# Performance work log

Measured on AMD Instinct MI355X. Metric: run time of the kernel, lower is better.

Reference implementation:

```python
import jax, jax.numpy as jnp
from jax import lax
import numpy as np

D_MODEL = 1024
BATCH = 8
SEQ = 8192
DEPTH = 2

CTX_LEN = 256
GRID_W = 64
W_BRANCH = 512
N_BRANCH = 3
CHUNK = 128
A_GROUPS = 4
A_GW = W_BRANCH // A_GROUPS
B_BLOCKS = 8
B_BW = W_BRANCH // B_BLOCKS
CONV_W = 4
CONV_PAD_L = 2
LRU_C = 8.0
C_HEADS = 8
C_HD = W_BRANCH // C_HEADS
WIN_R = 8
WIN_C = 16
ROPE_BASE = 10000.0
IN_SPLITS = (W_BRANCH,) * 9 + (N_BRANCH * D_MODEL,)
N_IN = 9 * W_BRANCH + N_BRANCH * D_MODEL
ALPHA = (2 * DEPTH) ** 0.25
BETA = (8 * DEPTH) ** -0.25
LN_EPS = 1e-5


def layer_norm(x, g, b):
    xf = x.astype(jnp.float32)
    mu = jnp.mean(xf, -1, keepdims=True)
    var = jnp.mean(jnp.square(xf - mu), -1, keepdims=True)
    y = (xf - mu) * lax.rsqrt(var + LN_EPS) * g.astype(jnp.float32) + b.astype(jnp.float32)
    return y.astype(x.dtype)


def split_cols(z):
    idx = [int(i) for i in np.cumsum(IN_SPLITS)[:-1]]
    return jnp.split(z, idx, axis=-1)


def heads(z):
    return z.reshape(*z.shape[:-1], C_HEADS, C_HD)


def chunk_sgu(u, v, ln_g, ln_b, w_s, b_s):
    bsz, L, _ = v.shape
    v = layer_norm(v, ln_g, ln_b).reshape(bsz, L // CHUNK, CHUNK, A_GROUPS, A_GW)
    v = jnp.einsum("gpq,bnqgc->bnpgc", w_s, v) + b_s.T[:, :, None]
    return u * v.reshape(bsz, L, W_BRANCH)


def depthwise_conv_centred(x, w, b):
    L = x.shape[1]
    xp = jnp.pad(x, ((0, 0), (CONV_PAD_L, CONV_W - 1 - CONV_PAD_L), (0, 0)))
    return b + sum(xp[:, j:j + L] * w[j] for j in range(CONV_W))


def rglru_coeffs(x, wa, ba, wx, bx, lam):
    bsz, L, _ = x.shape
    xb = x.reshape(bsz, L, B_BLOCKS, B_BW)
    r = jax.nn.sigmoid(jnp.einsum("blhi,hij->blhj", xb, wa).reshape(bsz, L, W_BRANCH) + ba)
    i = jax.nn.sigmoid(jnp.einsum("blhi,hij->blhj", xb, wx).reshape(bsz, L, W_BRANCH) + bx)
    log_a = -LRU_C * r.astype(jnp.float32) * jax.nn.softplus(-lam.astype(jnp.float32))
    a = jnp.exp(log_a)
    b = jnp.sqrt(-jnp.expm1(2.0 * log_a)) * (i * x).astype(jnp.float32)
    return a, b


def linear_scan(a, b, h0, reverse):
    idx = -1 if reverse else 0
    b = b.at[:, idx].add(a[:, idx] * h0)

    def combine(left, right):
        al, bl = left
        ar, br = right
        return ar * al, ar * bl + br

    _, h = lax.associative_scan(combine, (a, b), reverse=reverse, axis=1)
    return h


def rglru_bidir(x_lat, x_ctx, conv_w, conv_b, wa, ba, wx, bx, lam, with_ctx):
    xl = depthwise_conv_centred(x_lat, conv_w, conv_b)
    xc = depthwise_conv_centred(x_ctx, conv_w, conv_b)
    h0 = jnp.zeros((x_lat.shape[0], W_BRANCH), jnp.float32)
    ys_lat, ys_ctx = [], []
    for d, rev in enumerate((False, True)):
        a_c, b_c = rglru_coeffs(xc, wa[d], ba[d], wx[d], bx[d], lam[d])
        h_c = linear_scan(a_c, b_c, h0, rev)
        h_fin = h_c[:, 0] if rev else h_c[:, -1]
        a_l, b_l = rglru_coeffs(xl, wa[d], ba[d], wx[d], bx[d], lam[d])
        ys_lat.append(linear_scan(a_l, b_l, h_fin, rev))
        if with_ctx:
            ys_ctx.append(h_c)
    y_lat = (ys_lat[0] + ys_lat[1]).astype(x_lat.dtype)
    y_ctx = (ys_ctx[0] + ys_ctx[1]).astype(x_ctx.dtype) if with_ctx else None
    return y_lat, y_ctx


def rope_2d(x, rows, cols):
    half = C_HD // 2
    quarter = half // 2
    inv_freq = ROPE_BASE ** (-jnp.arange(quarter, dtype=jnp.float32) / quarter)

    def rotate(xa, p):
        ang = p.astype(jnp.float32)[:, None] * inv_freq
        cos = jnp.cos(ang)[None, :, None, :]
        sin = jnp.sin(ang)[None, :, None, :]
        xa = xa.astype(jnp.float32)
        x1, x2 = xa[..., :quarter], xa[..., quarter:]
        return jnp.concatenate([x1 * cos - x2 * sin, x1 * sin + x2 * cos], -1)

    out = jnp.concatenate([rotate(x[..., :half], rows), rotate(x[..., half:], cols)], -1)
    return out.astype(x.dtype)


def neighbourhood_attention(q, k, v, k_ctx, v_ctx, rpb):
    bsz, L, nh, hd = q.shape
    rows = L // GRID_W
    wr = min(WIN_R, rows)
    scale = hd ** -0.5
    qg = q.reshape(bsz, rows, GRID_W, nh, hd)
    kg = k.reshape(bsz, rows, GRID_W, nh, hd)
    vg = v.reshape(bsz, rows, GRID_W, nh, hd)
    qc = jnp.arange(GRID_W)
    c0 = jnp.clip(qc - WIN_C // 2, 0, GRID_W - WIN_C)
    col_idx = c0[:, None] + jnp.arange(WIN_C)[None, :]
    col_bias_idx = col_idx - qc[:, None] + (WIN_C - 1)

    def row_block(r):
        r0 = jnp.clip(r - wr // 2, 0, rows - wr)
        k_rows = lax.dynamic_slice_in_dim(kg, r0, wr, axis=1)
        v_rows = lax.dynamic_slice_in_dim(vg, r0, wr, axis=1)
        k_win = k_rows[:, :, col_idx]
        v_win = v_rows[:, :, col_idx]
        q_r = lax.dynamic_index_in_dim(qg, r, axis=1, keepdims=False)
        s_loc = jnp.einsum("bqhd,bsqchd->bhqsc", q_r, k_win).astype(jnp.float32) * scale
        row_off = r0 + jnp.arange(wr) - r + (WIN_R - 1)
        bias = rpb[:, row_off[None, :, None], col_bias_idx[:, None, :]]
        s_loc = s_loc + bias[None].astype(jnp.float32)
        s_ctx = jnp.einsum("bqhd,bkhd->bhqk", q_r, k_ctx).astype(jnp.float32) * scale
        s = jnp.concatenate([s_loc.reshape(bsz, nh, GRID_W, wr * WIN_C), s_ctx], -1)
        p = jax.nn.softmax(s, -1).astype(v.dtype)
        p_loc = p[..., :wr * WIN_C].reshape(bsz, nh, GRID_W, wr, WIN_C)
        p_ctx = p[..., wr * WIN_C:]
        return (jnp.einsum("bhqsc,bsqchd->bqhd", p_loc, v_win)
                + jnp.einsum("bhqk,bkhd->bqhd", p_ctx, v_ctx))

    out = lax.map(row_block, jnp.arange(rows))
    return out.transpose(1, 0, 2, 3, 4).reshape(bsz, L, nh * hd)


def context_attention(q, k, v):
    s = jnp.einsum("bqhd,bkhd->bhqk", q, k).astype(jnp.float32) * C_HD ** -0.5
    p = jax.nn.softmax(s, -1).astype(v.dtype)
    o = jnp.einsum("bhqk,bkhd->bqhd", p, v)
    return o.reshape(*o.shape[:2], W_BRANCH)


def merge_project(x, ys, g_m, gate, w_br, w_out, ln_g, ln_b):
    g = jax.nn.sigmoid(g_m)
    m = sum(g[..., n * D_MODEL:(n + 1) * D_MODEL] * (ys[n] @ w_br[n]) for n in range(N_BRANCH))
    return layer_norm(ALPHA * x + gate * (m @ w_out), ln_g, ln_b)


def setup_inputs(seed: int = 0) -> dict:
    key = jax.random.key(seed)
    ks = jax.random.split(key, 32)
    f32 = jnp.float32
    nrm = lambda k, shape, s: (jax.random.normal(k, shape, f32) * s).astype(f32)
    a0 = jax.random.uniform(ks[20], (DEPTH, 2, W_BRANCH), f32, minval=0.9, maxval=0.999)
    a_base = a0 ** (1.0 / LRU_C)
    lam = jnp.log(a_base) - jnp.log1p(-a_base)
    return {
        "x": nrm(ks[0], (BATCH, SEQ, D_MODEL), 1.0),
        "c": nrm(ks[1], (BATCH, D_MODEL), 1.0),
        "ctx": nrm(ks[2], (BATCH, CTX_LEN, D_MODEL), 1.0),
        "c_ctx": nrm(ks[3], (D_MODEL,), 1.0),
        "w_ada": nrm(ks[4], (DEPTH, D_MODEL, 3 * D_MODEL), 0.3 * D_MODEL ** -0.5),
        "b_ada": nrm(ks[5], (DEPTH, 3 * D_MODEL), 0.02),
        "w_in": nrm(ks[6], (DEPTH, D_MODEL, N_IN), D_MODEL ** -0.5),
        "b_in": nrm(ks[7], (DEPTH, N_IN), 0.02),
        "sgu_ln_g": 1.0 + nrm(ks[8], (DEPTH, W_BRANCH), 0.02),
        "sgu_ln_b": nrm(ks[9], (DEPTH, W_BRANCH), 0.02),
        "w_s": nrm(ks[10], (DEPTH, A_GROUPS, CHUNK, CHUNK), CHUNK ** -0.5),
        "b_s": 1.0 + nrm(ks[11], (DEPTH, A_GROUPS, CHUNK), 0.1),
        "conv_w": nrm(ks[12], (DEPTH, CONV_W, W_BRANCH), CONV_W ** -0.5),
        "conv_b": nrm(ks[13], (DEPTH, W_BRANCH), 0.02),
        "lru_wa": nrm(ks[14], (DEPTH, 2, B_BLOCKS, B_BW, B_BW), B_BW ** -0.5),
        "lru_ba": nrm(ks[15], (DEPTH, 2, W_BRANCH), 0.02),
        "lru_wx": nrm(ks[16], (DEPTH, 2, B_BLOCKS, B_BW, B_BW), B_BW ** -0.5),
        "lru_bx": nrm(ks[17], (DEPTH, 2, W_BRANCH), 0.02),
        "lru_lam": lam.astype(f32),
        "rpb": nrm(ks[18], (DEPTH, C_HEADS, 2 * WIN_R - 1, 2 * WIN_C - 1), 0.1),
        "w_br": nrm(ks[19], (DEPTH, N_BRANCH, W_BRANCH, D_MODEL), BETA * W_BRANCH ** -0.5),
        "w_out": nrm(ks[21], (DEPTH, D_MODEL, D_MODEL), BETA * D_MODEL ** -0.5),
        "ln_g": 1.0 + nrm(ks[22], (DEPTH, D_MODEL), 0.02),
        "ln_b": nrm(ks[23], (DEPTH, D_MODEL), 0.02),
    }


def reference(x, c, ctx, c_ctx, w_ada, b_ada, w_in, b_in, sgu_ln_g, sgu_ln_b, w_s, b_s,
              conv_w, conv_b, lru_wa, lru_ba, lru_wx, lru_bx, lru_lam, rpb, w_br, w_out,
              ln_g, ln_b):
    L = x.shape[1]
    pos = jnp.arange(L)
    rows_pos, cols_pos = pos // GRID_W, pos % GRID_W
    xc = ctx
    sc = jax.nn.silu(c)
    scc = jax.nn.silu(c_ctx)
    gelu = lambda t: jax.nn.gelu(t, approximate=False)
    for l in range(DEPTH):
        with_ctx = l < DEPTH - 1
        shift, scale, gate = jnp.split(sc @ w_ada[l] + b_ada[l], 3, axis=-1)
        shift_c, scale_c, gate_c = jnp.split(scc @ w_ada[l] + b_ada[l], 3, axis=-1)
        u = x * (1.0 + scale[:, None]) + shift[:, None]
        uc = xc * (1.0 + scale_c) + shift_c
        a_u, a_v, a_g, b_x, b_g, c_q, c_k, c_v, c_g, g_m = split_cols(u @ w_in[l] + b_in[l])
        a_uc, a_vc, a_gc, b_xc, b_gc, c_qc, c_kc, c_vc, c_gc, g_mc = split_cols(uc @ w_in[l] + b_in[l])

        y_a = chunk_sgu(gelu(a_u), gelu(a_v), sgu_ln_g[l], sgu_ln_b[l], w_s[l], b_s[l]) * jax.nn.silu(a_g)
        y_b, y_bc = rglru_bidir(b_x, b_xc, conv_w[l], conv_b[l], lru_wa[l], lru_ba[l],
                                lru_wx[l], lru_bx[l], lru_lam[l], with_ctx)
        y_b = y_b * jax.nn.silu(b_g)
        q = rope_2d(heads(c_q), rows_pos, cols_pos)
        k = rope_2d(heads(c_k), rows_pos, cols_pos)
        k_ctx, v_ctx = heads(c_kc), heads(c_vc)
        y_c = neighbourhood_attention(q, k, heads(c_v), k_ctx, v_ctx, rpb[l]) * jax.nn.silu(c_g)

        x_new = merge_project(x, (y_a, y_b, y_c), g_m, gate[:, None], w_br[l], w_out[l], ln_g[l], ln_b[l])
        if with_ctx:
            y_ac = chunk_sgu(gelu(a_uc), gelu(a_vc), sgu_ln_g[l], sgu_ln_b[l], w_s[l], b_s[l]) * jax.nn.silu(a_gc)
            y_bc = y_bc * jax.nn.silu(b_gc)
            y_cc = context_attention(heads(c_qc), k_ctx, v_ctx) * jax.nn.silu(c_gc)
            xc = merge_project(xc, (y_ac, y_bc, y_cc), g_mc, gate_c, w_br[l], w_out[l], ln_g[l], ln_b[l])
        x = x_new
    return x
```

## Files before the change

### kernel.hip

```cpp
#include <hip/hip_runtime.h>
#include <hip/hip_cooperative_groups.h>
#include <cstdio>
namespace cg = cooperative_groups;


typedef unsigned short u16;
using bf16x8 = __attribute__((ext_vector_type(8))) short;
using f32x16 = __attribute__((ext_vector_type(16))) float;
#define DI __device__ __forceinline__
#define MFMA(a, b, c) __builtin_amdgcn_mfma_f32_32x32x16_bf16((a), (b), (c), 0, 0, 0)

constexpr int T_LAT = 65536;
constexpr int T_CTX = 2048;
constexpr int NTOK = T_LAT + T_CTX;
constexpr int DM = 1024;
constexpr int NIN = 7680;
constexpr int ZC = 4096;
constexpr int NTHREADS = 512;
constexpr int LDS_BYTES = 163840;
constexpr float ALPHA_DN = 1.4142135623730951f;

constexpr size_t OFF_WTIN = 0;
constexpr size_t OFF_WTBR = OFF_WTIN + 2ull * 7680 * 1024 * 2;
constexpr size_t OFF_WTOUT = OFF_WTBR + 2ull * 3 * 1024 * 512 * 2;
constexpr size_t OFF_LRUW = OFF_WTOUT + 2ull * 1024 * 1024 * 2;
constexpr size_t OFF_WSB = OFF_LRUW + 2ull * 2 * 2 * 8 * 4096 * 2;
constexpr size_t OFF_BIASP = OFF_WSB + 2ull * 4 * 128 * 128 * 2;
constexpr size_t OFF_MOD = OFF_BIASP + 65536;
constexpr size_t OFF_ROPE = OFF_MOD + 262144;
constexpr size_t OFF_AGG = OFF_ROPE + 16384;
constexpr size_t AGG_HALF = 528ull * 2 * 512 * 4;
constexpr size_t OFF_U = OFF_AGG + 2 * AGG_HALF;
constexpr size_t OFF_M = OFF_U + (size_t)NTOK * 1024 * 2;
constexpr size_t OFF_Z = OFF_M + (size_t)NTOK * 1024 * 2;
constexpr size_t OFF_VTL = OFF_Z + (size_t)NTOK * ZC * 2;
constexpr size_t OFF_VTC = OFF_VTL + 8ull * 512 * 8192 * 2;
constexpr size_t OFF_GS = OFF_VTC + 8ull * 512 * 256 * 2;
constexpr size_t OFF_RCTX = OFF_GS + 256ull * 256 * 256 * 2;
constexpr size_t OFF_BAR = OFF_RCTX + (size_t)T_CTX * 1024 * 4;
constexpr size_t WS_END = OFF_BAR + 256;

struct Params {
  const float *x, *c, *ctx, *c_ctx, *w_ada, *b_ada, *w_in, *b_in, *sgu_ln_g, *sgu_ln_b, *w_s, *b_s,
      *conv_w, *conv_b, *lru_wa, *lru_ba, *lru_wx, *lru_bx, *lru_lam, *rpb, *w_br, *w_out, *ln_g, *ln_b;
  float* out;
  char* ws;
};

DI unsigned pk2(float a, float b) {
  typedef __bf16 bf2 __attribute__((ext_vector_type(2)));
  typedef float f2 __attribute__((ext_vector_type(2)));
  f2 v = {a, b};
  bf2 r = __builtin_convertvector(v, bf2);
  return __builtin_bit_cast(unsigned, r);
}
DI u16 f2bf(float a) { return (u16)(pk2(a, 0.f) & 0xffffu); }
DI float bflo(unsigned v) { return __uint_as_float(v << 16); }
DI float bfhi(unsigned v) { return __uint_as_float(v & 0xffff0000u); }
DI float bf2f(u16 v) { return __uint_as_float(((unsigned)v) << 16); }
DI int thr() { int t = threadIdx.x; asm volatile("" : "+v"(t)); return t; }
DI int crow(int i, int hh) { return (i & 3) + 8 * (i >> 2) + 4 * hh; }
DI float sigmoidf_(float x) { return __builtin_amdgcn_rcpf(1.f + __expf(-x)); }
DI float siluf_(float x) { return x * __builtin_amdgcn_rcpf(1.f + __expf(-x)); }
DI float geluf_(float x) { return 0.5f * x * (1.f + erff(x * 0.70710678118654752f)); }
DI float gelu_as_(float v) {
  const float av = fabsf(v), t = __builtin_amdgcn_rcpf(av * 0.2316418882f + 1.0f);
  float q = t * 0.5307027145f + (-0.7265760135f); q = q * t + 0.7107068705f; q = q * t + (-0.142248368f); q = q * t + 0.127414796f; q = q * t;
  const float e = __builtin_amdgcn_exp2f((v * v) * (-0.72134752044f));
  const float m = v * (q * e);
  return v < 0.f ? m : v - m;
}

DI void gload16_asm(bf16x8& d, const void* p) { asm volatile("global_load_dwordx4 %0, %1, off" : "=v"(d) : "v"(p) : "memory"); }
DI void vm_wait0_4(bf16x8& a, bf16x8& b, bf16x8& c, bf16x8& d) {
  asm volatile("s_waitcnt vmcnt(0)" : "+v"(a), "+v"(b), "+v"(c), "+v"(d) : : "memory");
}

template <int WGP, int WGQ, int WP, int WQ, int BK>
DI void gemm_core(f32x16 (&acc)[WP][WQ], const u16* __restrict__ Pg, int ldp, const u16* __restrict__ Qg, int ldq,
                  int K, char* lds) {
  constexpr int BP = WGP * WP * 32, BQ = WGQ * WQ * 32, CPR = BK / 8, ROWB = BK * 2;
  constexpr int RPL = 16 / CPR, RPP = NTHREADS / CPR;
  constexpr int NPP = BP / RPP, NQP = (BQ + RPP - 1) / RPP;
  constexpr bool QPART = (BQ % RPP) != 0;
  constexpr int STG = (BP + NQP * RPP) * ROWB;
  static_assert(BP % RPP == 0, "BP");
  static_assert(!QPART || NQP == 1, "QPART");
  static_assert(2 * STG <= LDS_BYTES, "LDS");
  const int tid = thr(), lane = tid & 63, wave = tid >> 6, n = lane & 31, hh = lane >> 5;
  const int wp = wave / WGQ, wq = wave % WGQ;
  const int lrow = tid / CPR, ccl = tid % CPR;
  const int ccg = ccl ^ ((lrow / RPL) % CPR);
  const int lrowq = QPART ? (lrow % BQ) : lrow;
  const unsigned voffP = (unsigned)(lrow * ldp + ccg * 8) * 2u, voffQ = (unsigned)(lrowq * ldq + ccg * 8) * 2u;
  const char* Pb = (const char*)Pg;
  const char* Qb = (const char*)Qg;
#define GC_STAGE(kt_, buf_)                                                                                  \
  {                                                                                                          \
    const int ko_ = (kt_) * BK * 2;                                                                          \
    char* nb_ = lds + (buf_) * STG + tid * 16;                                                               \
    _Pragma("unroll") for (int i = 0; i < NPP; ++i)                                                          \
        __builtin_amdgcn_global_load_lds((const unsigned*)(Pb + ((size_t)i * RPP * ldp * 2 + ko_) + voffP), \
// ... 570 lines not shown
    asm volatile("s_waitcnt vmcnt(0)" : "+v"(sgr[0]), "+v"(sgr[1]), "+v"(sgr[2]), "+v"(sgr[3]), "+v"(sgr[4]), "+v"(sgr[5]), "+v"(sgr[6]), "+v"(sgr[7]),
                 "+v"(sgr[8]), "+v"(sgr[9]), "+v"(sgr[10]), "+v"(sgr[11]), "+v"(sgr[12]), "+v"(sgr[13]), "+v"(sgr[14]), "+v"(sgr[15]) : : "memory");
    if (DIR == 1)
      asm volatile("" : "+v"(oldr[0]), "+v"(oldr[1]), "+v"(oldr[2]), "+v"(oldr[3]), "+v"(oldr[4]), "+v"(oldr[5]), "+v"(oldr[6]), "+v"(oldr[7]),
                   "+v"(oldr[8]), "+v"(oldr[9]), "+v"(oldr[10]), "+v"(oldr[11]), "+v"(oldr[12]), "+v"(oldr[13]), "+v"(oldr[14]), "+v"(oldr[15]) : : "memory");
#pragma unroll
    for (int i = 0; i < 16; ++i) {
      u16* zr = zc + (size_t)((i & 3) + 8 * (i >> 2)) * ZC;
      const float sg = __uint_as_float(sgr[i] << 16);
      if (DIR == 0) {
        zr[1 * 512] = f2bf(B[i] * sg);
        zr[2 * 512] = f2bf(A[i] * sg);
      } else {
        const float old = __uint_as_float(oldr[i] << 16);
        zr[1 * 512] = f2bf(old + B[i] * sg);
        zr[4 * 512] = f2bf(A[i] * sg);
      }
    }
  }
  if (hh == 0) {
    float* aggA = (float*)(p.ws + OFF_AGG);
    float* aggH = (float*)(p.ws + OFF_AGG + AGG_HALF);
    aggA[(size_t)(tile * 2 + DIR) * 512 + ch] = Cp;
    aggH[(size_t)(tile * 2 + DIR) * 512 + ch] = Ch;
  }
}

DI void lru_tile(const Params& p, int l, int tile, char* lds) {
  constexpr int XS = 520;
  u16* xs = (u16*)lds;
  const u16* zall = (const u16*)(p.ws + OFF_Z);
  const int tid = thr();
  int seqbase, pos0, seqlen;
  if (tile < 512) { seqbase = (tile >> 6) * 8192; pos0 = (tile & 63) * 128; seqlen = 8192; }
  else { int j = tile - 512; seqbase = T_LAT + (j >> 1) * 256; pos0 = (j & 1) * 128; seqlen = 256; }
  {
    const int c0 = (tid & 63) * 8, t0 = (tid >> 6) * 16;
    float cw[4][8], cb[8];
#pragma unroll
    for (int e = 0; e < 8; ++e) {
      cb[e] = p.conv_b[l * 512 + c0 + e];
#pragma unroll
      for (int j = 0; j < 4; ++j) cw[j][e] = p.conv_w[(l * 4 + j) * 512 + c0 + e];
    }
    float r0[8], r1[8], r2[8], r3[8];
    auto ldrow = [&](int pos, float (&r)[8]) {
      if (pos >= 0 && pos < seqlen) {
        uint4 raw = *(const uint4*)(zall + (size_t)(seqbase + pos) * ZC + 3 * 512 + c0);
        r[0] = bflo(raw.x); r[1] = bfhi(raw.x); r[2] = bflo(raw.y); r[3] = bfhi(raw.y);
        r[4] = bflo(raw.z); r[5] = bfhi(raw.z); r[6] = bflo(raw.w); r[7] = bfhi(raw.w);
      } else {
#pragma unroll
        for (int e = 0; e < 8; ++e) r[e] = 0.f;
      }
    };
    ldrow(pos0 + t0 - 2, r0);
    ldrow(pos0 + t0 - 1, r1);
    ldrow(pos0 + t0, r2);
#pragma unroll
    for (int i = 0; i < 16; ++i) {
      ldrow(pos0 + t0 + i + 1, r3);
      float o[8];
#pragma unroll
      for (int e = 0; e < 8; ++e) o[e] = cb[e] + cw[0][e] * r0[e] + cw[1][e] * r1[e] + cw[2][e] * r2[e] + cw[3][e] * r3[e];
      *(uint4*)(xs + (t0 + i) * XS + c0) = make_uint4(pk2(o[0], o[1]), pk2(o[2], o[3]), pk2(o[4], o[5]), pk2(o[6], o[7]));
#pragma unroll
      for (int e = 0; e < 8; ++e) { r0[e] = r1[e]; r1[e] = r2[e]; r2[e] = r3[e]; }
    }
  }
  __syncthreads();
  {
    const int lane = tid & 63, h = tid >> 6;
    u16* z = (u16*)(p.ws + OFF_Z) + (size_t)tile * 128 * ZC;
    const u16* lruw = (const u16*)(p.ws + OFF_LRUW);
    for (int ct = 0; ct < 2; ++ct) lru_unit<0>(p, l, tile, h, ct, xs, z, lruw, lane);
    for (int ct = 0; ct < 2; ++ct) lru_unit<1>(p, l, tile, h, ct, xs, z, lruw, lane);
  }
  __syncthreads();
}

DI void attn_item(const Params& p, int l, int item, char* lds) {
  float* rpbs = (float*)lds;
  const int tid = thr(), lane = tid & 63, h = tid >> 6, n = lane & 31, hh = lane >> 5;
  for (int i = tid; i < 8 * 465; i += NTHREADS) rpbs[i] = p.rpb[(size_t)l * 8 * 465 + i] * 1.4426950408889634f;
  __syncthreads();
  u16* z = (u16*)(p.ws + OFF_Z);
  const u16* vtl = (const u16*)(p.ws + OFF_VTL);
  const u16* vtc = (const u16*)(p.ws + OFF_VTC);
  const bool latent = item < 1024;
  int b, r = 0, qbase, r0 = 0;
  if (latent) { b = item >> 7; r = item & 127; qbase = b * 8192 + r * 64; r0 = min(max(r - 4, 0), 120); }
  else { int j = item - 1024; b = j >> 2; qbase = T_LAT + b * 256 + (j & 3) * 64; }
  const int nsteps = latent ? 12 : 4;
  const float* rp = rpbs + h * 465;
  {
    char* qlds = lds + 16384 + h * 8192 + lane * 16;
    char* kst = lds + 81920 + h * 9728;
    char* vst = kst + 4608;
#pragma unroll
    for (int t = 0; t < 2; ++t)
#pragma unroll
      for (int ks = 0; ks < 4; ++ks)
        *(bf16x8*)(qlds + t * 4096 + ks * 1024) = *(const bf16x8*)(z + (size_t)(qbase + t * 32 + n) * ZC + 5 * 512 + h * 64 + ks * 16 + hh * 8);
    f32x16 O[2][2];
#pragma unroll
    for (int t = 0; t < 2; ++t)
#pragma unroll
      for (int i = 0; i < 16; ++i) { O[t][0][i] = 0.f; O[t][1][i] = 0.f; }
    float m[2] = {-1e30f, -1e30f}, lsum[2] = {0.f, 0.f};
    int qcs[2]; unsigned long long vmask[2];
#pragma unroll
    for (int t = 0; t < 2; ++t) { qcs[t] = t * 32 + n; const int c0 = min(max(qcs[t] - 8, 0), 48); vmask[t] = 0xFFFFull << c0; }
    const int krow0 = lane >> 3, kch = lane & 7, vrow0 = lane >> 2, vch = lane & 3;
    bf16x8 R[8];
    auto issue = [&](int st) {
      int kt0, koff, vld;
      const u16* vb;
      if (st < 8) { kt0 = T_LAT + b * 256 + st * 32; vb = vtc + (size_t)(b * 512 + h * 64) * 256; koff = st * 32; vld = 256; }
      else { const int kr = r0 + ((st - 8) >> 1), half = (st - 8) & 1; kt0 = b * 8192 + kr * 64 + half * 32;
             vb = vtl + (size_t)(b * 512 + h * 64) * 8192; koff = kr * 64 + half * 32; vld = 8192; }
#pragma unroll
      for (int i = 0; i < 4; ++i) {
        const int row = krow0 + 8 * i;
        const int key = (row & 19) | ((row & 4) << 1) | ((row & 8) >> 1);
        gload16_asm(R[i], z + (size_t)(kt0 + key) * ZC + 6 * 512 + h * 64 + kch * 8);
      }
#pragma unroll
      for (int i = 0; i < 4; ++i) gload16_asm(R[4 + i], vb + (size_t)(vrow0 + 16 * i) * vld + koff + vch * 8);
    };
    auto commit = [&]() {
      vm_wait0_4(R[0], R[1], R[2], R[3]);
      vm_wait0_4(R[4], R[5], R[6], R[7]);
      asm volatile("" ::: "memory");
#pragma unroll
      for (int i = 0; i < 4; ++i) *(bf16x8*)(kst + (krow0 + 8 * i) * 144 + kch * 16) = R[i];
#pragma unroll
      for (int i = 0; i < 4; ++i) *(bf16x8*)(vst + (vrow0 + 16 * i) * 80 + vch * 16) = R[4 + i];
      asm volatile("s_waitcnt lgkmcnt(0)" ::: "memory");
    };
    const int ns32 = nsteps * 2;
    issue(0);
    commit();
    for (int st = 0; st < ns32; ++st) {
      if (st + 1 < ns32) issue(st + 1);
      bf16x8 Ku[4], Vu[4];
#pragma unroll
      for (int ks = 0; ks < 4; ++ks) Ku[ks] = *(const bf16x8*)(kst + n * 144 + (ks * 2 + hh) * 16);
#pragma unroll
      for (int s2 = 0; s2 < 2; ++s2)
#pragma unroll
        for (int dt = 0; dt < 2; ++dt) Vu[s2 * 2 + dt] = *(const bf16x8*)(vst + (dt * 32 + n) * 80 + (s2 * 2 + hh) * 16);
#pragma unroll
      for (int t = 0; t < 2; ++t) {
        f32x16 S;
#pragma unroll
        for (int i = 0; i < 16; ++i) S[i] = 0.f;
#pragma unroll
        for (int ks = 0; ks < 4; ++ks) S = MFMA(Ku[ks], *(const bf16x8*)(qlds + t * 4096 + ks * 1024), S);
        if (st >= 8) {
          const int kr = r0 + ((st - 8) >> 1), half = (st - 8) & 1;
          const int kbase = half * 32 + 8 * hh;
          const float* rrow = rp + (kr - r + 7) * 31;
          const int dbase = kbase + 15 - qcs[t];
          const unsigned w = (unsigned)(vmask[t] >> kbase);
#pragma unroll
          for (int i = 0; i < 16; ++i) {
            const int pos = 16 * (i >> 3) + (i & 7);
            const float bias = rrow[min(max(dbase + pos, 0), 30)];
            S[i] = ((w >> pos) & 1u) ? (S[i] + bias) : -1e30f;
          }
        }
        float mt = -1e30f;
#pragma unroll
        for (int i = 0; i < 16; ++i) mt = fmaxf(mt, S[i]);
        mt = fmaxf(mt, __shfl_xor(mt, 32));
        if (__builtin_amdgcn_ballot_w64(mt > m[t] + 8.f) != 0ull) {
          const float mn = fmaxf(m[t], mt);
          const float alpha = __builtin_amdgcn_exp2f(m[t] - mn);
          m[t] = mn;
          lsum[t] *= alpha;
#pragma unroll
          for (int i = 0; i < 16; ++i) { O[t][0][i] *= alpha; O[t][1][i] *= alpha; }
        }
        float ps = 0.f;
#pragma unroll
        for (int i = 0; i < 16; ++i) { const float e = __builtin_amdgcn_exp2f(S[i] - m[t]); S[i] = e; ps += e; }
        lsum[t] += ps;
#pragma unroll
        for (int s2 = 0; s2 < 2; ++s2) {
          typedef unsigned u32x4 __attribute__((ext_vector_type(4)));
          u32x4 pw;
          pw[0] = pk2(S[8 * s2 + 0], S[8 * s2 + 1]);
          pw[1] = pk2(S[8 * s2 + 2], S[8 * s2 + 3]);
          pw[2] = pk2(S[8 * s2 + 4], S[8 * s2 + 5]);
          pw[3] = pk2(S[8 * s2 + 6], S[8 * s2 + 7]);
          const bf16x8 Pf = __builtin_bit_cast(bf16x8, pw);
#pragma unroll
          for (int dt = 0; dt < 2; ++dt) O[t][dt] = MFMA(Vu[s2 * 2 + dt], Pf, O[t][dt]);
        }
      }
      if (st + 1 < ns32) { asm volatile("" ::: "memory"); commit(); }
    }
#pragma unroll
    for (int t = 0; t < 2; ++t) {
      const float ltot = lsum[t] + __shfl_xor(lsum[t], 32);
      const float inv = __builtin_amdgcn_rcpf(ltot);
      u16* zr = z + (size_t)(qbase + t * 32 + n) * ZC;
#pragma unroll
      for (int dt = 0; dt < 2; ++dt)
#pragma unroll
        for (int g = 0; g < 4; ++g) {
          const int d0 = h * 64 + dt * 32 + 8 * g + 4 * hh;
          const uint2 cg2 = *(const uint2*)(zr + 7 * 512 + d0);
          uint2 o;
          o.x = pk2(O[t][dt][4 * g + 0] * inv * bflo(cg2.x), O[t][dt][4 * g + 1] * inv * bfhi(cg2.x));
          o.y = pk2(O[t][dt][4 * g + 2] * inv * bflo(cg2.y), O[t][dt][4 * g + 3] * inv * bfhi(cg2.y));
          *(uint2*)(zr + 5 * 512 + d0) = o;
        }
    }
  }
  __syncthreads();
}

DI void phase2(const Params& p, int l, char* lds) {
  const int ntile = (l == 0) ? 528 : 528;
  const int nattn = (l == 0) ? 1056 : 1024;
  for (int it = blockIdx.x; it < ntile + nattn; it += gridDim.x) {
    if (it < ntile) {
      if (it < 512 || l == 0) sgu_tile(p, l, it, lds);
      lru_tile(p, l, it, lds);
    } else {
      attn_item(p, l, it - ntile, lds);
    }
  }
}

DI void phase2b(const Params& p, int l, char* lds) {
  const float* aggA = (const float*)(p.ws + OFF_AGG);
  const float* aggH = (const float*)(p.ws + OFF_AGG + AGG_HALF);
  float* car = (float*)lds;
  const int tid = thr();
  const int ntile = (l == 0) ? 528 : 512;
  for (int tile = blockIdx.x; tile < ntile; tile += gridDim.x) {
    {
      const int ch = tid;
      float hf = 0.f, hr = 0.f;
      if (tile < 512) {
        const int b = tile >> 6, nn = tile & 63;
        for (int j = 0; j < 2; ++j) { int t = 512 + 2 * b + j; hf = aggA[(size_t)(t * 2) * 512 + ch] * hf + aggH[(size_t)(t * 2) * 512 + ch]; }
        for (int j = 0; j < nn; ++j) { int t = 64 * b + j; hf = aggA[(size_t)(t * 2) * 512 + ch] * hf + aggH[(size_t)(t * 2) * 512 + ch]; }
        for (int j = 1; j >= 0; --j) { int t = 512 + 2 * b + j; hr = aggA[(size_t)(t * 2 + 1) * 512 + ch] * hr + aggH[(size_t)(t * 2 + 1) * 512 + ch]; }
        for (int j = 63; j > nn; --j) { int t = 64 * b + j; hr = aggA[(size_t)(t * 2 + 1) * 512 + ch] * hr + aggH[(size_t)(t * 2 + 1) * 512 + ch]; }
      } else {
        const int b = (tile - 512) >> 1, nn = (tile - 512) & 1;
        if (nn == 1) { int t = 512 + 2 * b; hf = aggH[(size_t)(t * 2) * 512 + ch]; }
        else { int t = 512 + 2 * b + 1; hr = aggH[(size_t)(t * 2 + 1) * 512 + ch]; }
      }
      car[ch] = hf;
      car[512 + ch] = hr;
    }
    __syncthreads();
    {
      const int c0 = (tid & 63) * 8, t0 = (tid >> 6) * 16;
      float cf[8], cr[8];
#pragma unroll
      for (int e = 0; e < 8; ++e) { cf[e] = car[c0 + e]; cr[e] = car[512 + c0 + e]; }
      u16* z = (u16*)(p.ws + OFF_Z) + (size_t)tile * 128 * ZC;
#pragma unroll 4
      for (int i = 0; i < 16; ++i) {
        u16* zr = z + (size_t)(t0 + i) * ZC + c0;
        const uint4 yp = *(const uint4*)(zr + 512), pf = *(const uint4*)(zr + 1024), pr = *(const uint4*)(zr + 2048);
        uint4 o;
        o.x = pk2(bflo(yp.x) + bflo(pf.x) * cf[0] + bflo(pr.x) * cr[0], bfhi(yp.x) + bfhi(pf.x) * cf[1] + bfhi(pr.x) * cr[1]);
        o.y = pk2(bflo(yp.y) + bflo(pf.y) * cf[2] + bflo(pr.y) * cr[2], bfhi(yp.y) + bfhi(pf.y) * cf[3] + bfhi(pr.y) * cr[3]);
        o.z = pk2(bflo(yp.z) + bflo(pf.z) * cf[4] + bflo(pr.z) * cr[4], bfhi(yp.z) + bfhi(pf.z) * cf[5] + bfhi(pr.z) * cr[5]);
        o.w = pk2(bflo(yp.w) + bflo(pf.w) * cf[6] + bflo(pr.w) * cr[6], bfhi(yp.w) + bfhi(pf.w) * cf[7] + bfhi(pr.w) * cr[7]);
        *(uint4*)(zr + 512) = o;
      }
    }
    __syncthreads();
  }
}

struct EpiP3 {
  static constexpr bool PERM = true, AFTER_DRAIN = false;
  u16* gs;
  u16* mbuf; const float* biasg;
  DI void operator()(const pg8::f32x4 (&acc)[2][2][4][2], const pg8::SubUnit& u, int wr, int wc, int fr, int fq) const {
    asm volatile("" : "+v"(fr), "+v"(fq));
    const int cl0 = wc * 32 + 8 * fq;
    if (u.kind == 0) {
      pg8::f32x4 bv[2][2];
#pragma unroll
      for (int bj = 0; bj < 2; ++bj)
#pragma unroll
        for (int n = 0; n < 2; ++n) bv[bj][n] = *(const pg8::f32x4*)(biasg + u.nb * 1024 + u.pn * 256 + cl0 + bj * 128 + 4 * n);
#pragma unroll
      for (int ai = 0; ai < 2; ++ai)
#pragma unroll
        for (int m = 0; m < 4; ++m) {
          const int rl = ai * 128 + wr * 64 + m * 16 + fr;
#pragma unroll
          for (int bj = 0; bj < 2; ++bj) {
            const pg8::f32x4 v0 = acc[ai][bj][m][0] + bv[bj][0], v1 = acc[ai][bj][m][1] + bv[bj][1];
            *(uint4*)(gs + rl * 256 + cl0 + bj * 128) =
                make_uint4(pk2(sigmoidf_(v0[0]), sigmoidf_(v0[1])), pk2(sigmoidf_(v0[2]), sigmoidf_(v0[3])),
                           pk2(sigmoidf_(v1[0]), sigmoidf_(v1[1])), pk2(sigmoidf_(v1[2]), sigmoidf_(v1[3])));
          }
        }
    } else {
#pragma unroll
      for (int ai = 0; ai < 2; ++ai)
#pragma unroll
        for (int m = 0; m < 4; ++m) {
          const int rl = ai * 128 + wr * 64 + m * 16 + fr;
          u16* mrow = mbuf + (size_t)(u.pm * 256 + rl) * 1024 + u.pn * 256 + cl0;
#pragma unroll
          for (int bj = 0; bj < 2; ++bj) {
            const uint4 g = *(const uint4*)(gs + rl * 256 + cl0 + bj * 128);
            const pg8::f32x4 a0 = acc[ai][bj][m][0], a1 = acc[ai][bj][m][1];
            float r0 = bflo(g.x) * a0[0], r1 = bfhi(g.x) * a0[1], r2 = bflo(g.y) * a0[2], r3 = bfhi(g.y) * a0[3];
            float r4 = bflo(g.z) * a1[0], r5 = bfhi(g.z) * a1[1], r6 = bflo(g.w) * a1[2], r7 = bfhi(g.w) * a1[3];
            if (u.nb != 0) {
              const uint4 o = *(const uint4*)(mrow + bj * 128);
              r0 += bflo(o.x); r1 += bfhi(o.x); r2 += bflo(o.y); r3 += bfhi(o.y);
              r4 += bflo(o.z); r5 += bfhi(o.z); r6 += bflo(o.w); r7 += bfhi(o.w);
            }
            *(uint4*)(mrow + bj * 128) = make_uint4(pk2(r0, r1), pk2(r2, r3), pk2(r4, r5), pk2(r6, r7));
          }
        }
    }
  }
};
struct SchedP3 {
  pg8::StaticOrder tiles;
  const char *u, *wg, *z, *wbr;
  DI bool next(int i, pg8::SubUnit& su) const {
    const int ti = i / 6, sub = i - ti * 6;
    pg8::Unit t;
    if (!tiles.next(ti, t)) return false;
    su.pm = t.pm; su.pn = t.pn; su.nb = sub >> 1; su.kind = sub & 1;
    if (su.kind == 0) {
      su.a = u + (size_t)t.pm * 256 * 1024 * 2;
      su.b = wg + (size_t)(su.nb * 1024 + t.pn * 256) * 1024 * 2;
    } else {
      const int slotcol = (su.nb == 0) ? 0 : (su.nb == 1 ? 512 : 5 * 512);
      su.a = z + ((size_t)t.pm * 256 * ZC + slotcol) * 2;
      su.b = wbr + (size_t)(su.nb * 1024 + t.pn * 256) * 512 * 2;
    }
    return true;
  }
};

DI void phase3(const Params& p, int l, char* lds) {
  EpiP3 E;
  E.gs = (u16*)(p.ws + OFF_GS) + (size_t)blockIdx.x * 65536;
  E.mbuf = (u16*)(p.ws + OFF_M);
  E.biasg = (const float*)(p.ws + OFF_BIASP) + l * NIN + 4608;
  SchedP3 S;
  S.tiles.init(l == 0 ? NTOK : T_LAT, 1024, gridDim.x, blockIdx.x);
  S.u = p.ws + OFF_U;
  S.wg = p.ws + OFF_WTIN + ((size_t)l * NIN + 4608) * 1024 * 2;
  S.z = p.ws + OFF_Z;
  S.wbr = p.ws + OFF_WTBR + (size_t)l * 3 * 1024 * 512 * 2;
  pg8::Kinds kd;
  kd.lda0 = 1024; kd.ldb0 = 1024; kd.nt0 = 16;
  kd.lda1 = ZC;   kd.ldb1 = 512;  kd.nt1 = 8;
  pg8::gemm_stream2<EpiP3, SchedP3>((PG8_LAS unsigned char*)lds, kd, S, E);
}

struct EpiP4 {
  static constexpr bool PERM = false, AFTER_DRAIN = false;
  const float *x, *ctx, *mod; float *out, *rctx; int l;
  DI void operator()(const pg8::f32x4 (&acc)[2][2][4][2], const pg8::Unit& u, int wr, int wc, int fr, int fq) const {
    asm volatile("" : "+v"(fr), "+v"(fq));
    const int c0 = u.pn * 256 + wc * 32 + 4 * fq;
    const int tok0 = u.pm * 256;
    const int bidx = tok0 < T_LAT ? (tok0 >> 13) : 8;
    const float* gate = mod + (size_t)(l * 9 + bidx) * 3072 + 2048 + c0;
    pg8::f32x4 gv[2][2];
#pragma unroll
    for (int bj = 0; bj < 2; ++bj)
#pragma unroll
      for (int n = 0; n < 2; ++n) gv[bj][n] = *(const pg8::f32x4*)(gate + bj * 128 + n * 16);
#pragma unroll
    for (int ai = 0; ai < 2; ++ai)
#pragma unroll
      for (int m = 0; m < 4; ++m) {
        const int tok = tok0 + ai * 128 + wr * 64 + m * 16 + fr;
        const float* xr; float* dst;
        if (tok < T_LAT) { xr = (l == 0 ? x : out) + (size_t)tok * 1024 + c0; dst = out + (size_t)tok * 1024 + c0; }
        else { xr = ctx + (size_t)(tok - T_LAT) * 1024 + c0; dst = rctx + (size_t)(tok - T_LAT) * 1024 + c0; }
#pragma unroll
        for (int bj = 0; bj < 2; ++bj)
#pragma unroll
          for (int n = 0; n < 2; ++n) {
            const pg8::f32x4 xv = *(const pg8::f32x4*)(xr + bj * 128 + n * 16);
            *(pg8::f32x4*)(dst + bj * 128 + n * 16) = xv * ALPHA_DN + gv[bj][n] * acc[ai][bj][m][n];
          }
      }
  }
};
DI void phase4a(const Params& p, int l, char* lds) {
  EpiP4 E;
  E.x = p.x; E.ctx = p.ctx; E.mod = (const float*)(p.ws + OFF_MOD); E.out = p.out; E.rctx = (float*)(p.ws + OFF_RCTX); E.l = l;
  pg8::StaticOrder S;
  S.init(l == 0 ? NTOK : T_LAT, 1024, gridDim.x, blockIdx.x);
  pg8::gemm_phase<EpiP4, pg8::StaticOrder>((PG8_LAS unsigned char*)lds, (const u16*)(p.ws + OFF_M), 1024,
                                          (const u16*)(p.ws + OFF_WTOUT) + (size_t)l * 1024 * 1024, 1024, 1024, S, E);
}
DI void phase4b(const Params& p, int l) {
  const float* mod = (const float*)(p.ws + OFF_MOD);
  float* rctx = (float*)(p.ws + OFF_RCTX);
  u16* u = (u16*)(p.ws + OFF_U);
  const int tid = thr(), lane = tid & 63, wave = tid >> 6;
  const int nrows = (l == 0) ? NTOK : T_LAT;
  float4 lg[4], lb[4];
#pragma unroll
  for (int i = 0; i < 4; ++i) { lg[i] = *(const float4*)(p.ln_g + l * 1024 + i * 256 + lane * 4); lb[i] = *(const float4*)(p.ln_b + l * 1024 + i * 256 + lane * 4); }
  for (int row = blockIdx.x * 8 + wave; row < nrows; row += gridDim.x * 8) {
    float* src = row < T_LAT ? p.out + (size_t)row * 1024 : rctx + (size_t)(row - T_LAT) * 1024;
    float4 v[4];
#pragma unroll
    for (int i = 0; i < 4; ++i) v[i] = *(const float4*)(src + i * 256 + lane * 4);
    float s = 0.f;
#pragma unroll
    for (int i = 0; i < 4; ++i) s += (v[i].x + v[i].y) + (v[i].z + v[i].w);
#pragma unroll
    for (int o = 32; o > 0; o >>= 1) s += __shfl_xor(s, o);
    const float mean = s * (1.f / 1024.f);
    float ss = 0.f;
#pragma unroll
    for (int i = 0; i < 4; ++i) { v[i].x -= mean; v[i].y -= mean; v[i].z -= mean; v[i].w -= mean; ss += (v[i].x * v[i].x + v[i].y * v[i].y) + (v[i].z * v[i].z + v[i].w * v[i].w); }
#pragma unroll
    for (int o = 32; o > 0; o >>= 1) ss += __shfl_xor(ss, o);
    const float rstd = rsqrtf(ss * (1.f / 1024.f) + 1e-5f);
    const int bidx = row < T_LAT ? (row >> 13) : 8;
    const float* m1 = mod + (size_t)(9 + bidx) * 3072;
#pragma unroll
    for (int i = 0; i < 4; ++i) {
      const int ch = i * 256 + lane * 4;
      float4 y;
      y.x = v[i].x * rstd * lg[i].x + lb[i].x; y.y = v[i].y * rstd * lg[i].y + lb[i].y;
      y.z = v[i].z * rstd * lg[i].z + lb[i].z; y.w = v[i].w * rstd * lg[i].w + lb[i].w;
      if (l == 0) {
        if (row < T_LAT) *(float4*)(p.out + (size_t)row * 1024 + ch) = y;
        const float4 sh = *(const float4*)(m1 + ch), scl = *(const float4*)(m1 + 1024 + ch);
        uint2 w;
        w.x = pk2(y.x * (1.f + scl.x) + sh.x, y.y * (1.f + scl.y) + sh.y);
        w.y = pk2(y.z * (1.f + scl.z) + sh.z, y.w * (1.f + scl.w) + sh.w);
        *(uint2*)(u + (size_t)row * 1024 + ch) = w;
      } else {
        *(float4*)(p.out + (size_t)row * 1024 + ch) = y;
      }
    }
  }
}

DI void grid_barrier(unsigned* ctr, unsigned target) {
  asm volatile("s_waitcnt vmcnt(0) lgkmcnt(0)" ::: "memory");
  __syncthreads();
  if (threadIdx.x == 0) {
    __builtin_amdgcn_fence(__ATOMIC_RELEASE, "agent");
    asm volatile("s_waitcnt vmcnt(0)" ::: "memory");
    __hip_atomic_fetch_add(ctr, 1u, __ATOMIC_RELAXED, __HIP_MEMORY_SCOPE_AGENT);
    while (__hip_atomic_load(ctr, __ATOMIC_RELAXED, __HIP_MEMORY_SCOPE_AGENT) < target) __builtin_amdgcn_s_sleep(2);
    __builtin_amdgcn_fence(__ATOMIC_ACQUIRE, "agent");
    asm volatile("s_waitcnt vmcnt(0)" ::: "memory");
  }
  __syncthreads();
}

__global__ void __launch_bounds__(NTHREADS) hybrid_fwd(Params p) {
  extern __shared__ __attribute__((aligned(16))) char lds[];
  cg::grid_group grid = cg::this_grid();
#define OPQ(q_) Params q_ = p; { size_t o_ = 0; asm volatile("" : "+s"(o_)); q_.ws = p.ws + o_; q_.out = p.out + o_; }
  { OPQ(q) phase0(q, lds); }
  grid.sync();
  unsigned* bar_ = (unsigned*)(p.ws + OFF_BAR); unsigned bt_ = 0;
#define GBAR() do { bt_ += gridDim.x; grid_barrier(bar_, bt_); } while (0)
  { OPQ(q) phase0b(q); }
  GBAR();
#define LAYER(l)                          \
  { OPQ(q) phase1(q, l, lds); }           \
  GBAR();                            \
  { OPQ(q) phase2(q, l, lds); }           \
  GBAR();                            \
  { OPQ(q) phase2b(q, l, lds); }          \
  GBAR();                            \
  { OPQ(q) phase3(q, l, lds); }           \
  GBAR();                            \
  { OPQ(q) phase4a(q, l, lds); }          \
  GBAR();                            \
  { OPQ(q) phase4b(q, l); }
  LAYER(0)
  GBAR();
  LAYER(1)
#undef LAYER
#undef OPQ
#undef GBAR
}

extern "C" void kernel_launch(void* const* d_in, const int* in_sizes, int n_in, void* d_out, int out_size, void* d_ws,
                              size_t ws_size, hipStream_t stream) {
  static int grid_blocks = 0;
  if (!grid_blocks) {
    static const int expect[24] = {67108864, 8192, 2097152, 1024, 6291456, 6144, 15728640, 15360, 1024, 1024, 131072, 1024,
                                   4096, 1024, 131072, 2048, 131072, 2048, 2048, 7440, 3145728, 2097152, 2048, 2048};
    bool ok = (n_in == 24) && (out_size == 67108864);
    for (int i = 0; ok && i < 24; ++i) ok = (in_sizes[i] == expect[i]);
    if (!ok || ws_size < WS_END) {
      fprintf(stderr, "kernel_launch: unexpected n_in %d or ws_size %zu (< %zu)\n", n_in, ws_size, (size_t)WS_END);
      grid_blocks = -1;
      return;
    }
    int dev = 0, cus = 0, per_cu = 0;
    hipGetDevice(&dev);
    hipDeviceGetAttribute(&cus, hipDeviceAttributeMultiprocessorCount, dev);
    hipFuncSetAttribute((const void*)hybrid_fwd, hipFuncAttributeMaxDynamicSharedMemorySize, LDS_BYTES);
    hipOccupancyMaxActiveBlocksPerMultiprocessor(&per_cu, (const void*)hybrid_fwd, NTHREADS, LDS_BYTES);
    if (per_cu < 1) per_cu = 1;
    grid_blocks = cus * per_cu;
    (void)hipGetLastError();
  }
  if (grid_blocks < 0) return;
  Params p{};
  const float** pp = (const float**)&p;
  for (int i = 0; i < 24; ++i) pp[i] = (const float*)d_in[i];
  p.out = (float*)d_out;
  p.ws = (char*)d_ws;
  void* args[] = {&p};
  hipError_t e = hipLaunchCooperativeKernel((const void*)hybrid_fwd, dim3(grid_blocks), dim3(NTHREADS), args, LDS_BYTES, stream);
  if (e != hipSuccess) fprintf(stderr, "cooperative launch failed: %s (grid %d)\n", hipGetErrorString(e), grid_blocks);
}
```

Baseline: 5.745 ms.

## Register-stage attention K/V, pad RPB table, and overlap context GEMM tiles in layer 0

Attention K/V tiles are now loaded straight from global memory into double-buffered registers in MFMA operand layout, removing the LDS staging stores and reloads. The relative-position-bias table is padded to 128 entries per row so the per-element clamp can be dropped. LDS is reduced accordingly. In layer 0 with a 256-block grid, phase3 and phase4a are restructured so the context-token tiles of phase3 are computed by 32 blocks alongside the latent phase4a tiles in the same barrier interval, with the context phase4a tiles run after. This trades uncoalesced direct global loads and more complex scheduling for fewer LDS round-trips and less barrier idle time.

```diff
diff --git a/kernel.hip b/kernel.hip
--- a/kernel.hip
+++ b/kernel.hip
@@ -17,7 +17,7 @@
 constexpr int NIN = 7680;
 constexpr int ZC = 4096;
 constexpr int NTHREADS = 512;
-constexpr int LDS_BYTES = 163840;
+constexpr int LDS_BYTES = 147456;
 constexpr float ALPHA_DN = 1.4142135623730951f;
 
 constexpr size_t OFF_WTIN = 0;
@@ -754,7 +754,10 @@
 DI void attn_item(const Params& p, int l, int item, char* lds) {
   float* rpbs = (float*)lds;
   const int tid = thr(), lane = tid & 63, h = tid >> 6, n = lane & 31, hh = lane >> 5;
-  for (int i = tid; i < 8 * 465; i += NTHREADS) rpbs[i] = p.rpb[(size_t)l * 8 * 465 + i] * 1.4426950408889634f;
+  for (int i = tid; i < 8 * 15 * 128; i += NTHREADS) {
+    const int hd = i >> 7, x = (i & 127) - 48;
+    rpbs[i] = (x >= 0 && x < 31) ? p.rpb[(size_t)l * 8 * 465 + hd * 31 + x] * 1.4426950408889634f : 0.f;
+  }
   __syncthreads();
   u16* z = (u16*)(p.ws + OFF_Z);
   const u16* vtl = (const u16*)(p.ws + OFF_VTL);
@@ -764,11 +767,10 @@
   if (latent) { b = item >> 7; r = item & 127; qbase = b * 8192 + r * 64; r0 = min(max(r - 4, 0), 120); }
   else { int j = item - 1024; b = j >> 2; qbase = T_LAT + b * 256 + (j & 3) * 64; }
   const int nsteps = latent ? 12 : 4;
-  const float* rp = rpbs + h * 465;
+  const int sw = (n & 19) | ((n & 4) << 1) | ((n & 8) >> 1);
+  const float* rp = rpbs + h * (15 * 128);
   {
-    char* qlds = lds + 16384 + h * 8192 + lane * 16;
-    char* kst = lds + 81920 + h * 9728;
-    char* vst = kst + 4608;
+    char* qlds = lds + 65536 + h * 8192 + lane * 16;
 #pragma unroll
     for (int t = 0; t < 2; ++t)
 #pragma unroll
@@ -783,45 +785,25 @@
     int qcs[2]; unsigned long long vmask[2];
 #pragma unroll
     for (int t = 0; t < 2; ++t) { qcs[t] = t * 32 + n; const int c0 = min(max(qcs[t] - 8, 0), 48); vmask[t] = 0xFFFFull << c0; }
-    const int krow0 = lane >> 3, kch = lane & 7, vrow0 = lane >> 2, vch = lane & 3;
-    bf16x8 R[8];
-    auto issue = [&](int st) {
+    bf16x8 Kc[4], Vc[4], Kn[4], Vn[4];
+    auto issue = [&](int st, bf16x8 (&Kd)[4], bf16x8 (&Vd)[4]) {
       int kt0, koff, vld;
       const u16* vb;
       if (st < 8) { kt0 = T_LAT + b * 256 + st * 32; vb = vtc + (size_t)(b * 512 + h * 64) * 256; koff = st * 32; vld = 256; }
       else { const int kr = r0 + ((st - 8) >> 1), half = (st - 8) & 1; kt0 = b * 8192 + kr * 64 + half * 32;
              vb = vtl + (size_t)(b * 512 + h * 64) * 8192; koff = kr * 64 + half * 32; vld = 8192; }
-#pragma unroll
-      for (int i = 0; i < 4; ++i) {
-        const int row = krow0 + 8 * i;
-        const int key = (row & 19) | ((row & 4) << 1) | ((row & 8) >> 1);
-        gload16_asm(R[i], z + (size_t)(kt0 + key) * ZC + 6 * 512 + h * 64 + kch * 8);
-      }
-#pragma unroll
-      for (int i = 0; i < 4; ++i) gload16_asm(R[4 + i], vb + (size_t)(vrow0 + 16 * i) * vld + koff + vch * 8);
-    };
-    auto commit = [&]() {
-      vm_wait0_4(R[0], R[1], R[2], R[3]);
-      vm_wait0_4(R[4], R[5], R[6], R[7]);
-      asm volatile("" ::: "memory");
-#pragma unroll
-      for (int i = 0; i < 4; ++i) *(bf16x8*)(kst + (krow0 + 8 * i) * 144 + kch * 16) = R[i];
-#pragma unroll
-      for (int i = 0; i < 4; ++i) *(bf16x8*)(vst + (vrow0 + 16 * i) * 80 + vch * 16) = R[4 + i];
-      asm volatile("s_waitcnt lgkmcnt(0)" ::: "memory");
+      const u16* kp = z + (size_t)(kt0 + sw) * ZC + 6 * 512 + h * 64 + hh * 8;
+#pragma unroll
+      for (int ks = 0; ks < 4; ++ks) gload16_asm(Kd[ks], kp + ks * 16);
+#pragma unroll
+      for (int s2 = 0; s2 < 2; ++s2)
+#pragma unroll
+        for (int dt = 0; dt < 2; ++dt)
+          gload16_asm(Vd[s2 * 2 + dt], vb + (size_t)(dt * 32 + n) * vld + koff + 16 * s2 + 8 * hh);
     };
     const int ns32 = nsteps * 2;
-    issue(0);
-    commit();
-    for (int st = 0; st < ns32; ++st) {
-      if (st + 1 < ns32) issue(st + 1);
-      bf16x8 Ku[4], Vu[4];
-#pragma unroll
-      for (int ks = 0; ks < 4; ++ks) Ku[ks] = *(const bf16x8*)(kst + n * 144 + (ks * 2 + hh) * 16);
-#pragma unroll
-      for (int s2 = 0; s2 < 2; ++s2)
-#pragma unroll
-        for (int dt = 0; dt < 2; ++dt) Vu[s2 * 2 + dt] = *(const bf16x8*)(vst + (dt * 32 + n) * 80 + (s2 * 2 + hh) * 16);
+    auto step = [&](int st, bf16x8 (&Ku)[4], bf16x8 (&Vu)[4], bf16x8 (&Kp)[4], bf16x8 (&Vp)[4]) {
+      if (st + 1 < ns32) issue(st + 1, Kp, Vp);
 #pragma unroll
       for (int t = 0; t < 2; ++t) {
         f32x16 S;
@@ -832,14 +814,12 @@
         if (st >= 8) {
           const int kr = r0 + ((st - 8) >> 1), half = (st - 8) & 1;
           const int kbase = half * 32 + 8 * hh;
-          const float* rrow = rp + (kr - r + 7) * 31;
-          const int dbase = kbase + 15 - qcs[t];
+          const float* rrow = rp + (kr - r + 7) * 128 + 48 + (kbase + 15 - qcs[t]);
           const unsigned w = (unsigned)(vmask[t] >> kbase);
 #pragma unroll
           for (int i = 0; i < 16; ++i) {
             const int pos = 16 * (i >> 3) + (i & 7);
-            const float bias = rrow[min(max(dbase + pos, 0), 30)];
-            S[i] = ((w >> pos) & 1u) ? (S[i] + bias) : -1e30f;
+            S[i] = ((w >> pos) & 1u) ? (S[i] + rrow[pos]) : -1e30f;
           }
         }
         float mt = -1e30f;
@@ -871,7 +851,17 @@
           for (int dt = 0; dt < 2; ++dt) O[t][dt] = MFMA(Vu[s2 * 2 + dt], Pf, O[t][dt]);
         }
       }
-      if (st + 1 < ns32) { asm volatile("" ::: "memory"); commit(); }
+      if (st + 1 < ns32) {
+        vm_wait0_4(Kp[0], Kp[1], Kp[2], Kp[3]);
+        vm_wait0_4(Vp[0], Vp[1], Vp[2], Vp[3]);
+      }
+    };
+    issue(0, Kc, Vc);
+    vm_wait0_4(Kc[0], Kc[1], Kc[2], Kc[3]);
+    vm_wait0_4(Vc[0], Vc[1], Vc[2], Vc[3]);
+    for (int st = 0; st < ns32; st += 2) {
+      step(st, Kc, Vc, Kn, Vn);
+      step(st + 1, Kn, Vn, Kc, Vc);
     }
 #pragma unroll
     for (int t = 0; t < 2; ++t) {
@@ -1006,11 +996,13 @@
 };
 struct SchedP3 {
   pg8::StaticOrder tiles;
+  int ctx_blk;
   const char *u, *wg, *z, *wbr;
   DI bool next(int i, pg8::SubUnit& su) const {
     const int ti = i / 6, sub = i - ti * 6;
     pg8::Unit t;
-    if (!tiles.next(ti, t)) return false;
+    if (ctx_blk >= 0) { if (ti > 0) return false; t.pm = 256 + (ctx_blk >> 2); t.pn = ctx_blk & 3; }
+    else if (!tiles.next(ti, t)) return false;
     su.pm = t.pm; su.pn = t.pn; su.nb = sub >> 1; su.kind = sub & 1;
     if (su.kind == 0) {
       su.a = u + (size_t)t.pm * 256 * 1024 * 2;
@@ -1024,13 +1016,15 @@
   }
 };
 
-DI void phase3(const Params& p, int l, char* lds) {
+DI void phase3(const Params& p, int l, char* lds, int mode = 0) {
+  if (mode == 2 && blockIdx.x >= 32) return;
   EpiP3 E;
   E.gs = (u16*)(p.ws + OFF_GS) + (size_t)blockIdx.x * 65536;
   E.mbuf = (u16*)(p.ws + OFF_M);
   E.biasg = (const float*)(p.ws + OFF_BIASP) + l * NIN + 4608;
   SchedP3 S;
-  S.tiles.init(l == 0 ? NTOK : T_LAT, 1024, gridDim.x, blockIdx.x);
+  S.tiles.init((l == 0 && mode == 0) ? NTOK : T_LAT, 1024, gridDim.x, blockIdx.x);
+  S.ctx_blk = (mode == 2) ? (int)blockIdx.x : -1;
   S.u = p.ws + OFF_U;
   S.wg = p.ws + OFF_WTIN + ((size_t)l * NIN + 4608) * 1024 * 2;
   S.z = p.ws + OFF_Z;
@@ -1073,13 +1067,26 @@
       }
   }
 };
-DI void phase4a(const Params& p, int l, char* lds) {
+struct SchedP4 {
+  pg8::StaticOrder so; int mode, c, G;
+  DI bool next(int i, pg8::Unit& u) const {
+    if (mode == 0) return so.next(i, u);
+    if (mode == 2) { if (c >= 32 || i > 0) return false; u.pm = 256 + (c >> 2); u.pn = c & 3; return true; }
+    int L;
+    if (c < 32) { if (i > 0) return false; L = c; } else L = 32 + (c - 32) + (G - 32) * i;
+    if (L >= 1024) return false;
+    u.pm = (L >> 5) * 8 + (L & 7); u.pn = (L >> 3) & 3;
+    return true;
+  }
+};
+DI void phase4a(const Params& p, int l, char* lds, int mode = 0) {
   EpiP4 E;
   E.x = p.x; E.ctx = p.ctx; E.mod = (const float*)(p.ws + OFF_MOD); E.out = p.out; E.rctx = (float*)(p.ws + OFF_RCTX); E.l = l;
-  pg8::StaticOrder S;
-  S.init(l == 0 ? NTOK : T_LAT, 1024, gridDim.x, blockIdx.x);
-  pg8::gemm_phase<EpiP4, pg8::StaticOrder>((PG8_LAS unsigned char*)lds, (const u16*)(p.ws + OFF_M), 1024,
-                                          (const u16*)(p.ws + OFF_WTOUT) + (size_t)l * 1024 * 1024, 1024, 1024, S, E);
+  SchedP4 S;
+  S.so.init(l == 0 ? NTOK : T_LAT, 1024, gridDim.x, blockIdx.x);
+  S.mode = mode; S.c = blockIdx.x; S.G = gridDim.x;
+  pg8::gemm_phase<EpiP4, SchedP4>((PG8_LAS unsigned char*)lds, (const u16*)(p.ws + OFF_M), 1024,
+                                  (const u16*)(p.ws + OFF_WTOUT) + (size_t)l * 1024 * 1024, 1024, 1024, S, E);
 }
 DI void phase4b(const Params& p, int l) {
   const float* mod = (const float*)(p.ws + OFF_MOD);
@@ -1160,10 +1167,21 @@
   GBAR();                            \
   { OPQ(q) phase2b(q, l, lds); }          \
   GBAR();                            \
-  { OPQ(q) phase3(q, l, lds); }           \
-  GBAR();                            \
-  { OPQ(q) phase4a(q, l, lds); }          \
-  GBAR();                            \
+  if (l == 0 && gridDim.x == 256) {       \
+      \
+      \
+    { OPQ(q) phase3(q, l, lds, 1); }      \
+    GBAR();                               \
+    { OPQ(q) phase3(q, l, lds, 2); }      \
+    { OPQ(q) phase4a(q, l, lds, 1); }     \
+    GBAR();                               \
+    { OPQ(q) phase4a(q, l, lds, 2); }     \
+  } else {                                \
+    { OPQ(q) phase3(q, l, lds, 0); }      \
+    GBAR();                               \
+    { OPQ(q) phase4a(q, l, lds, 0); }     \
+  }                                       \
+  GBAR();                                 \
   { OPQ(q) phase4b(q, l); }
   LAYER(0)
   GBAR();
```

Result: no change. 5.661 ms (-1.5%).
